# Performance work log

Measured on AMD Instinct MI355X. Metric: run time of the kernel, lower is better.

## Reference

```python
import jax, jax.numpy as jnp
from jax import lax

D_MODEL = 1024
BATCH = 2
SEQ = 8192
DEPTH = 2

GRID_W = 64
CTX_LEN = 256
N_EVEN = (DEPTH + 1) // 2
N_ODD = DEPTH // 2
N_MOD = 6
EPS = 1e-6
NEG = -1e30
D_LRU = D_MODEL // 2
LRU_HEADS = 8
LRU_HEAD_DIM = D_LRU // LRU_HEADS
LRU_C = 8.0
CONV_A_W = 4
D_SC = D_MODEL // 2
CONV_B_W = 3
RC_IN_WIDTH = 2 * D_LRU + 3 * D_SC
HEAD_DIM = 64
N_Q_HEADS = D_MODEL // HEAD_DIM
N_KV_HEADS = 4
GQA_GROUP = N_Q_HEADS // N_KV_HEADS
D_Q = N_Q_HEADS * HEAD_DIM
D_KV = N_KV_HEADS * HEAD_DIM
WINDOW = 128
BLOCK = 128
ROPE_BASE = 10000.0
ROPE_FREQS = HEAD_DIM // 4
D_FF = -(-8 * D_MODEL // (3 * 256)) * 256


def rmsnorm(x, g):
    x32 = x.astype(jnp.float32)
    y = x32 * lax.rsqrt(jnp.mean(x32 * x32, axis=-1, keepdims=True) + EPS)
    return (y * g.astype(jnp.float32)).astype(x.dtype)


def modulate(h, shift, scale):
    return h * (1 + scale) + shift


def swiglu(h, w_in, w_out):
    g, u = jnp.split(h @ w_in, 2, axis=-1)
    return (jax.nn.silu(g) * u) @ w_out


def depthwise_conv(x, w, pad):
    return lax.conv_general_dilated(
        x, w[:, None, :], window_strides=(1,), padding=[pad],
        dimension_numbers=('NWC', 'WIO', 'NWC'), feature_group_count=x.shape[-1])


def block_diag(x, w, b):
    B_, T, _ = x.shape
    xh = x.reshape(B_, T, LRU_HEADS, LRU_HEAD_DIM)
    return (jnp.einsum('bthi,hij->bthj', xh, w) + b).reshape(B_, T, D_LRU)


def rglru_coeffs(xc, r_w, r_b, i_w, i_b, lam):
    r = jax.nn.sigmoid(block_diag(xc, r_w, r_b).astype(jnp.float32))
    ig = jax.nn.sigmoid(block_diag(xc, i_w, i_b).astype(jnp.float32))
    log_a = -LRU_C * r * jax.nn.softplus(-lam.astype(jnp.float32))
    a = jnp.exp(log_a)
    mult = jnp.sqrt(jnp.maximum(-jnp.expm1(2.0 * log_a), 1e-12))
    return a, mult * ig * xc.astype(jnp.float32)


def _lin_combine(left, right):
    a_l, b_l = left
    a_r, b_r = right
    return a_r * a_l, a_r * b_l + b_r


def linear_scan(a, b, h0):
    a_cum, b_cum = lax.associative_scan(_lin_combine, (a, b), axis=1)
    h = a_cum * h0[:, None, :] + b_cum
    return h, h[:, -1]


def bidir_rglru(xc_c, xc_l, r_w, r_b, i_w, i_b, lam):
    outs_c, outs_l = [], []
    for d in range(2):
        ac, bc = rglru_coeffs(xc_c, r_w[d], r_b[d], i_w[d], i_b[d], lam[d])
        al, bl = rglru_coeffs(xc_l, r_w[d], r_b[d], i_w[d], i_b[d], lam[d])
        if d == 1:
            ac, bc, al, bl = (jnp.flip(t, axis=1) for t in (ac, bc, al, bl))
        hc, hc_last = linear_scan(ac, bc, jnp.zeros_like(ac[:, 0]))
        hl, _ = linear_scan(al, bl, hc_last)
        if d == 1:
            hc, hl = jnp.flip(hc, axis=1), jnp.flip(hl, axis=1)
        outs_c.append(hc)
        outs_l.append(hl)
    return outs_c[0] + outs_c[1], outs_l[0] + outs_l[1]


def rc_mixer(hc, hl, w_in, conv_a_w, conv_a_b, r_w, r_b, i_w, i_b, lam, conv_b_w, w_out, ctx_out):
    splits = [D_LRU, 2 * D_LRU, 2 * D_LRU + D_SC, 2 * D_LRU + 2 * D_SC]
    xa_c, ga_c, bg_c, cg_c, v_c = jnp.split(hc @ w_in, splits, axis=-1)
    xa_l, ga_l, bg_l, cg_l, v_l = jnp.split(hl @ w_in, splits, axis=-1)
    xa_c = depthwise_conv(xa_c, conv_a_w, (2, 1)) + conv_a_b
    xa_l = depthwise_conv(xa_l, conv_a_w, (2, 1)) + conv_a_b
    hsum_c, hsum_l = bidir_rglru(xa_c, xa_l, r_w, r_b, i_w, i_b, lam)

    def merge(hsum, ga, bg, cg, v):
        ya = hsum.astype(ga.dtype) * jax.nn.gelu(ga)
        yb = bg * depthwise_conv(cg * v, conv_b_w, (1, 1))
        return jnp.concatenate([ya, yb], axis=-1) @ w_out

    yl = merge(hsum_l, ga_l, bg_l, cg_l, v_l)
    yc = merge(hsum_c, ga_c, bg_c, cg_c, v_c) if ctx_out else None
    return yc, yl


def rope_2d(x, cos, sin):
    S = x.shape[1]
    bshape = (1, S) + (1,) * (x.ndim - 3) + (2, ROPE_FREQS)
    c, s = cos.reshape(bshape), sin.reshape(bshape)
    xr = x.reshape(x.shape[:-1] + (2, 2, ROPE_FREQS))
    x1, x2 = xr[..., 0, :], xr[..., 1, :]
    out = jnp.stack([x1 * c - x2 * s, x2 * c + x1 * s], axis=-2)
    return out.reshape(x.shape)


def attn_mixer(hc, hl, w_qkv, sink, w_out, cos, sin, ctx_out):
    B_, S, _ = hl.shape
    T = hc.shape[1]
    nb = S // BLOCK
    scale = HEAD_DIM ** -0.5

    def qkv(h):
        L = h.shape[1]
        q, k, v = jnp.split(h @ w_qkv, [D_Q, D_Q + D_KV], axis=-1)
        return (q.reshape(B_, L, N_KV_HEADS, GQA_GROUP, HEAD_DIM),
                k.reshape(B_, L, N_KV_HEADS, HEAD_DIM),
                v.reshape(B_, L, N_KV_HEADS, HEAD_DIM))

    ql, kl, vl = qkv(hl)
    qc, kc, vc = qkv(hc)
    ql, kl = rope_2d(ql, cos, sin), rope_2d(kl, cos, sin)
    sink32 = sink.astype(jnp.float32).reshape(N_KV_HEADS, GQA_GROUP, 1, 1)

    qb = ql.reshape(B_, nb, BLOCK, N_KV_HEADS, GQA_GROUP, HEAD_DIM) * scale

    def band(t):
        tb = t.reshape(B_, nb, BLOCK, N_KV_HEADS, HEAD_DIM)
        tp = jnp.pad(tb, ((0, 0), (1, 1), (0, 0), (0, 0), (0, 0)))
        return jnp.concatenate([tp[:, :-2], tp[:, 1:-1], tp[:, 2:]], axis=2)

    kw, vw = band(kl), band(vl)
    qi = jnp.arange(BLOCK)[:, None]
    kj = jnp.arange(3 * BLOCK)[None, :]
    in_window = jnp.abs(kj - BLOCK - qi) <= WINDOW
    kblk = jnp.arange(nb)[:, None] + (jnp.arange(3 * BLOCK) // BLOCK)[None, :] - 1
    valid = (kblk >= 0) & (kblk < nb)
    mask = in_window[None] & valid[:, None, :]

    s_win = jnp.einsum('bnqhgd,bnkhd->bnhgqk', qb, kw).astype(jnp.float32)
    s_win = jnp.where(mask[None, :, None, None], s_win, NEG)
    s_ctx = jnp.einsum('bnqhgd,bchd->bnhgqc', qb, kc).astype(jnp.float32)
    m = jnp.maximum(jnp.maximum(s_win.max(-1, keepdims=True), s_ctx.max(-1, keepdims=True)), sink32)
    e_win = jnp.exp(s_win - m)
    e_ctx = jnp.exp(s_ctx - m)
    denom = e_win.sum(-1, keepdims=True) + e_ctx.sum(-1, keepdims=True) + jnp.exp(sink32 - m)
    o = (jnp.einsum('bnhgqk,bnkhd->bnhgqd', e_win.astype(vl.dtype), vw)
         + jnp.einsum('bnhgqc,bchd->bnhgqd', e_ctx.astype(vl.dtype), vc))
    o = (o / denom.astype(o.dtype)).transpose(0, 1, 4, 2, 3, 5).reshape(B_, S, D_Q)
    yl = o @ w_out

    yc = None
    if ctx_out:
        sc = jnp.einsum('bihgd,bjhd->bhgij', qc * scale, kc).astype(jnp.float32)
        mc = jnp.maximum(sc.max(-1, keepdims=True), sink32)
        ec = jnp.exp(sc - mc)
        dc = ec.sum(-1, keepdims=True) + jnp.exp(sink32 - mc)
        oc = jnp.einsum('bhgij,bjhd->bhgid', ec.astype(vc.dtype), vc) / dc.astype(vc.dtype)
        yc = oc.transpose(0, 3, 1, 2, 4).reshape(B_, T, D_Q) @ w_out
    return yc, yl


def setup_inputs(seed: int = 0) -> dict:
    key = jax.random.key(seed)
    ks = iter(jax.random.split(key, 40))
    D = D_MODEL

    def nrm(shape, scale):
        return jax.random.normal(next(ks), shape, jnp.float32) * scale

    a_c = jax.random.uniform(next(ks), (N_EVEN, 2, D_LRU), jnp.float32, minval=0.9, maxval=0.999)
    sig = a_c ** (1.0 / LRU_C)
    rc_lambda = jnp.log(sig) - jnp.log1p(-sig)
    return {
        "x": nrm((BATCH, SEQ, D), 1.0),
        "c": nrm((BATCH, D), 1.0),
        "ctx": nrm((BATCH, CTX_LEN, D), 1.0),
        "c_ctx": nrm((D,), 1.0),
        "ada_w": nrm((DEPTH, D, N_MOD * D), 0.5 * D ** -0.5),
        "ada_b": nrm((DEPTH, N_MOD * D), 0.02),
        "norm_mix_g": 1.0 + nrm((DEPTH, D), 0.05),
        "norm_ffn_g": 1.0 + nrm((DEPTH, D), 0.05),
        "norm_final_g": 1.0 + nrm((D,), 0.05),
        "ffn_w_in": nrm((DEPTH, D, 2 * D_FF), D ** -0.5),
        "ffn_w_out": nrm((DEPTH, D_FF, D), D_FF ** -0.5),
        "rc_w_in": nrm((N_EVEN, D, RC_IN_WIDTH), D ** -0.5),
        "rc_conv_a_w": nrm((N_EVEN, CONV_A_W, D_LRU), CONV_A_W ** -0.5),
        "rc_conv_a_b": nrm((N_EVEN, D_LRU), 0.02),
        "rc_gate_r_w": nrm((N_EVEN, 2, LRU_HEADS, LRU_HEAD_DIM, LRU_HEAD_DIM), LRU_HEAD_DIM ** -0.5),
        "rc_gate_r_b": nrm((N_EVEN, 2, LRU_HEADS, LRU_HEAD_DIM), 0.02),
        "rc_gate_i_w": nrm((N_EVEN, 2, LRU_HEADS, LRU_HEAD_DIM, LRU_HEAD_DIM), LRU_HEAD_DIM ** -0.5),
        "rc_gate_i_b": nrm((N_EVEN, 2, LRU_HEADS, LRU_HEAD_DIM), 0.02),
        "rc_lambda": rc_lambda,
        "rc_conv_b_w": nrm((N_EVEN, CONV_B_W, D_SC), CONV_B_W ** -0.5),
        "rc_w_out": nrm((N_EVEN, D_LRU + D_SC, D), (D_LRU + D_SC) ** -0.5),
        "at_w_qkv": nrm((N_ODD, D, D_Q + 2 * D_KV), D ** -0.5),
        "at_sink": nrm((N_ODD, N_Q_HEADS), 0.5),
        "at_w_out": nrm((N_ODD, D_Q, D), D_Q ** -0.5),
    }


def reference(x, c, ctx, c_ctx, ada_w, ada_b, norm_mix_g, norm_ffn_g, norm_final_g,
              ffn_w_in, ffn_w_out, rc_w_in, rc_conv_a_w, rc_conv_a_b, rc_gate_r_w, rc_gate_r_b,
              rc_gate_i_w, rc_gate_i_b, rc_lambda, rc_conv_b_w, rc_w_out,
              at_w_qkv, at_sink, at_w_out):
    S = x.shape[1]
    ROWS = S // GRID_W
    row = jnp.repeat(jnp.arange(ROWS), GRID_W).astype(jnp.float32)
    col = jnp.tile(jnp.arange(GRID_W), ROWS).astype(jnp.float32)
    inv_freq = ROPE_BASE ** (-jnp.arange(ROPE_FREQS, dtype=jnp.float32) / ROPE_FREQS)
    ang = jnp.stack([row[:, None] * inv_freq, col[:, None] * inv_freq], axis=1)
    cos, sin = jnp.cos(ang).astype(x.dtype), jnp.sin(ang).astype(x.dtype)

    silu_c = jax.nn.silu(c)
    silu_cc = jax.nn.silu(c_ctx)
    xl, xc = x, ctx
    for i in range(DEPTH):
        last = i == DEPTH - 1
        j = i // 2
        mod_l = jnp.split((silu_c @ ada_w[i] + ada_b[i])[:, None, :], N_MOD, axis=-1)
        mod_c = jnp.split(silu_cc @ ada_w[i] + ada_b[i], N_MOD, axis=-1)
        sh1_l, sc1_l, g1_l, sh2_l, sc2_l, g2_l = mod_l
        sh1_c, sc1_c, g1_c, sh2_c, sc2_c, g2_c = mod_c

        hl = modulate(rmsnorm(xl, norm_mix_g[i]), sh1_l, sc1_l)
        hc = modulate(rmsnorm(xc, norm_mix_g[i]), sh1_c, sc1_c)
        if i % 2 == 0:
            yc, yl = rc_mixer(hc, hl, rc_w_in[j], rc_conv_a_w[j], rc_conv_a_b[j],
                              rc_gate_r_w[j], rc_gate_r_b[j], rc_gate_i_w[j], rc_gate_i_b[j],
                              rc_lambda[j], rc_conv_b_w[j], rc_w_out[j], not last)
        else:
            yc, yl = attn_mixer(hc, hl, at_w_qkv[j], at_sink[j], at_w_out[j], cos, sin, not last)

        xl = xl + g1_l * yl
        hl = modulate(rmsnorm(xl, norm_ffn_g[i]), sh2_l, sc2_l)
        xl = xl + g2_l * swiglu(hl, ffn_w_in[i], ffn_w_out[i])
        if not last:
            xc = xc + g1_c * yc
            hc = modulate(rmsnorm(xc, norm_ffn_g[i]), sh2_c, sc2_c)
            xc = xc + g2_c * swiglu(hc, ffn_w_in[i], ffn_w_out[i])
    return rmsnorm(xl, norm_final_g)
```

## Files before the change

### kernel.hip

```cpp
#include <hip/hip_runtime.h>
#include <hip/hip_cooperative_groups.h>
#include <cstdio>
#include <cstdint>
namespace cg = cooperative_groups;
namespace pg8 {
#define PG8_LAS __attribute__((address_space(3)))
typedef unsigned short bf16_t;
typedef short bf16x8 __attribute__((ext_vector_type(8)));
typedef float f32x4 __attribute__((ext_vector_type(4)));
typedef unsigned u32x4 __attribute__((ext_vector_type(4)));
constexpr int BM = 256, BK = 64, HALF = 128, HTB = HALF * BK * 2  , STAGE_BYTES = 8 * HTB, NXCD = 8, WGM = 8;

__host__ __device__ __forceinline__ int lds_byte(int r, int c) { const int st = (r >> 4) * 2 + (c >> 5), rr = r & 15, cc = c & 31, ob = rr * 64 + cc * 2; return st * 1024 + (ob ^ (((ob >> 9) & 1) << 5)); }
__host__ __device__ __forceinline__ void stage_rc(int b, int& R, int& C) { const int st = b / 1024, sb = b % 1024, swz = sb ^ (((sb >> 9) & 1) << 5); R = (st >> 1) * 16 + swz / 64; C = (st & 1) * 32 + (swz % 64) / 2; }
__host__ __device__ __forceinline__ int perm32(int rho) { const int n = rho >> 4, i = rho & 15; return 8 * (i >> 2) + 4 * n + (i & 3); }

struct Unit { int pm, pn, ord; };
struct Gemm { const bf16_t* A; const bf16_t* Bt; int M, N, K, ld; };

struct StaticOrder {
    int nM, nN, nwg, G, c;
    __host__ __device__ void init(int M, int N, int G_, int c_) { nM = M / BM; nN = N / BM; nwg = nM * nN; G = G_; c = c_; }
    __host__ __device__ bool next(int i, Unit& u) const {
        const long L = (long)i * G + c; if (L >= nwg) return false;
// ... 281 lines not shown
        const float* bp = bias + bs * NQKV + u.pn * 256 + cc;
        f32x4 bv[2][2];
#pragma unroll
        for (int bj = 0; bj < 2; ++bj)
#pragma unroll
            for (int n = 0; n < 2; ++n) bv[bj][n] = *(const f32x4*)(bp + bj * 128 + n * 16);
#pragma unroll
        for (int ai = 0; ai < 2; ++ai)
#pragma unroll
            for (int m = 0; m < 4; ++m) { const int r = u.pm * 256 + ai * 128 + wr * 64 + m * 16 + fr;
                const float rs = row_rstd(lds, u.ord, ai * 128 + wr * 64 + m * 16 + fr);
                const int s = r & (SEQ - 1); const int pos = ax ? (s & 63) : (s >> 6);
                f32x4 c4 = (f32x4){1.f, 1.f, 1.f, 1.f}, s4 = (f32x4){0.f, 0.f, 0.f, 0.f};
                if (rope_on) { c4 = *(const f32x4*)(ropec + pos * 16 + 4 * fq); s4 = *(const f32x4*)(ropes + pos * 16 + 4 * fq); }
                bf16* p = dst + (size_t)r * ld + cc;
#pragma unroll
                for (int bj = 0; bj < 2; ++bj) { const f32x4 x1 = acc[ai][bj][m][0] * rs + bv[bj][0], x2 = acc[ai][bj][m][1] * rs + bv[bj][1];
                    const f32x4 o1 = (x1 * c4 - x2 * s4) * scale, o2 = (x2 * c4 + x1 * s4) * scale;
                    *(u32x2*)(p + bj * 128) = pack4(o1); *(u32x2*)(p + bj * 128 + 16) = pack4(o2); } }
    }
};

DI void transpose_item(const float* W, int ldN, bf16* WT, int K, int k0, int src_n0, int dst_n0, LAS float* scr, int lane) {
#pragma unroll 8
    for (int i = 0; i < 32; ++i) { const int kk = 2 * i + (lane >> 5); scr[kk * 33 + (lane & 31)] = W[(size_t)(k0 + kk) * ldN + src_n0 + (lane & 31)]; }
    asm volatile("s_waitcnt lgkmcnt(0)" ::: "memory");
    const int c = lane & 7;
#pragma unroll
    for (int j = 0; j < 4; ++j) { const int n = (lane >> 3) + 8 * j; const LAS float* s = scr + (8 * c) * 33 + n;
        u32x4 o; o.x = pk2(s[0 * 33], s[1 * 33]); o.y = pk2(s[2 * 33], s[3 * 33]); o.z = pk2(s[4 * 33], s[5 * 33]); o.w = pk2(s[6 * 33], s[7 * 33]);
        *(u32x4*)(WT + (size_t)(dst_n0 + n) * K + k0 + 8 * c) = o; }
    asm volatile("s_waitcnt lgkmcnt(0)" ::: "memory");
}
DI void mat_item(int r, const float* W, int K, int N, bf16* WT, bool remap, LAS float* scr, int lane) {
    const int nblk = N / 32, kb = r / nblk, nb = r % nblk; const int dst_n0 = 32 * nb; int src_n0 = dst_n0;
    if (remap) { const int pn = dst_n0 >> 8, w = dst_n0 & 255; src_n0 = (w < 128) ? 128 * pn + w : DFF + 128 * pn + (w - 128); }
    transpose_item(W, N, WT, K, 64 * kb, src_n0, dst_n0, scr, lane);
}
DI void prologue(const Args& a, LAS unsigned char* lds, int tid, int lane, int wave) {
    unsigned char* ws = a.ws;
    {
        LAS float* scr = (LAS float*)(lds + wave * 16384);
        const int gw = blockIdx.x * NWAVES + wave, NGW = gridDim.x * NWAVES;
        constexpr int I0 = 16 * 80, I1 = 16 * 32, I2 = 16 * 176, I4 = 44 * 32, I6 = 16 * 48, I7 = 16 * 32;
        constexpr int NITEMS = I0 + I1 + 2 * I2 + 2 * I4 + I6 + I7;
        for (int it = gw; it < NITEMS; it += NGW) {
            int r = it;
            if (r < I0) { mat_item(r, a.in[11], 1024, RCW, (bf16*)(ws + WS_WRCIN), false, scr, lane); continue; } r -= I0;
// ... 21 lines not shown
        for (int idx = gt; idx < 2 * DLRU; idx += NT) sp8[idx] = -8.0f * log1pf(expf(-a.in[18][idx]));
        float* rc = (float*)(ws + WS_ROPEC); float* rs = (float*)(ws + WS_ROPES);
        for (int idx = gt; idx < 2048; idx += NT) {
            const int pos = idx >> 4, f = idx & 15;
            const float inv = (float)exp2(-(double)f * (13.287712379549449 / 16.0));
            const float ang = (float)pos * inv;
            double x = (double)ang; const double n = rint(x * 0.15915494309189535); x -= n * 6.283185307179586476925;
            const double x2 = x * x; double cs = 1.0, sn = 1.0;
            { double t = 1.0, s = 1.0;
              for (int i = 1; i <= 14; ++i) { t *= -x2 / (double)((2 * i - 1) * (2 * i)); s += t; } cs = s; }
            { double t = 1.0, s = 1.0;
              for (int i = 1; i <= 14; ++i) { t *= -x2 / (double)((2 * i) * (2 * i + 1)); s += t; } sn = s * x; }
            rc[idx] = (float)cs; rs[idx] = (float)sn;
        }
    }
    {
        LAS float* red = (LAS float*)lds;
        float* MOD = (float*)(ws + WS_MOD);
        for (int it = blockIdx.x; it < 192; it += gridDim.x) {
            __syncthreads();
            const int l = it / 96, n0 = (it % 96) * 64, cl = lane & 15, ksub = lane >> 4;
            f32x4 a0 = {0.f, 0.f, 0.f, 0.f}, a1 = a0, a2 = a0;
            const float* wbase = a.in[4] + (size_t)l * 1024 * 6144 + n0 + 4 * cl;
#pragma unroll 8
            for (int i = 0; i < 32; ++i) { const int k = 128 * wave + 4 * i + ksub;
                const f32x4 w = *(const f32x4*)(wbase + (size_t)k * 6144);
                const float s0 = siluf_(a.in[1][k]), s1 = siluf_(a.in[1][1024 + k]), s2 = siluf_(a.in[3][k]);
                a0 += w * s0; a1 += w * s1; a2 += w * s2; }
#pragma unroll
            for (int j = 0; j < 4; ++j) { a0[j] += __shfl_xor(a0[j], 16); a0[j] += __shfl_xor(a0[j], 32); a1[j] += __shfl_xor(a1[j], 16); a1[j] += __shfl_xor(a1[j], 32); a2[j] += __shfl_xor(a2[j], 16); a2[j] += __shfl_xor(a2[j], 32); }
            if (ksub == 0) {
#pragma unroll
                for (int j = 0; j < 4; ++j) { red[(wave * 3 + 0) * 64 + 4 * cl + j] = a0[j]; red[(wave * 3 + 1) * 64 + 4 * cl + j] = a1[j]; red[(wave * 3 + 2) * 64 + 4 * cl + j] = a2[j]; } }
            __syncthreads();
            if (tid < 192) { const int bs = tid >> 6, col = tid & 63; float s = a.in[5][l * 6144 + n0 + col];
#pragma unroll
                for (int w = 0; w < 8; ++w) s += red[(w * 3 + bs) * 64 + col];
                MOD[(size_t)(l * 3 + bs) * 6144 + n0 + col] = s; }
        }
        __syncthreads();
    }
}

DI void norm_mod_phase(const float* srcL, const float* srcC, int nrows, const float* g, const float* mod, int shk, int sck, bf16* dst, int wave, int lane) {
    const int gw = blockIdx.x * NWAVES + wave, NGW = gridDim.x * NWAVES;
    for (int row = gw; row < nrows; row += NGW) {
        const float* src = row < ML ? srcL + (size_t)row * DM : srcC + (size_t)(row - ML) * DM;
// ... 31 lines not shown
    for (int idx = gt; idx < 9 * 1024; idx += NT) { const int c = idx & 1023, bs = (idx >> 10) % 3, which = idx / 3072;
        const float g = which == 0 ? a.in[7][c] : (which == 1 ? a.in[6][DM + c] : a.in[7][DM + c]);
        const float sc = MOD[(size_t)((which == 0 ? 0 : 1) * 3 + bs) * 6144 + (which == 1 ? 1 : 4) * 1024 + c];
        GM[idx] = g * (1.0f + sc); }
    const int gw = blockIdx.x * NWAVES + wave, NGW = gridDim.x * NWAVES;
    for (int it = gw; it < 2 * DFF + NQKV + 2 * DFF; it += NGW) {
        int which, n; if (it < 2 * DFF) { which = 0; n = it; } else if (it < 2 * DFF + NQKV) { which = 1; n = it - 2 * DFF; } else { which = 2; n = it - 2 * DFF - NQKV; }
        const bf16* Bt = (const bf16*)(ws + (which == 0 ? WS_WFIN0 : (which == 1 ? WS_WQKV : WS_WFIN1))) + (size_t)n * DM + 16 * lane;
        const int N = which == 1 ? NQKV : 2 * DFF;
        const float* shb = MOD + (size_t)((which == 0 ? 0 : 1) * 3) * 6144 + (which == 1 ? 0 : 3) * 1024 + 16 * lane;
        const u32x4 w0 = *(const u32x4*)Bt, w1 = *(const u32x4*)(Bt + 8);
        const f32x4 wv[4] = {unpack4((u32x2){w0.x, w0.y}), unpack4((u32x2){w0.z, w0.w}), unpack4((u32x2){w1.x, w1.y}), unpack4((u32x2){w1.z, w1.w})};
        float acc[3];
#pragma unroll
        for (int bs = 0; bs < 3; ++bs) { float s_ = 0.f;
#pragma unroll
            for (int q = 0; q < 4; ++q) { const f32x4 sh = *(const f32x4*)(shb + bs * 6144 + 4 * q); s_ += (wv[q][0] * sh[0] + wv[q][1] * sh[1]) + (wv[q][2] * sh[2] + wv[q][3] * sh[3]); }
            acc[bs] = wave_sum(s_); }
        if (lane == 0) { float* o = BV + (size_t)which * 3 * (2 * DFF) + n; o[0] = acc[0]; o[N] = acc[1]; o[2 * N] = acc[2]; }
    }
}

constexpr int RG_UNITS = NB * NCH * 8;
DI float* rg_bcum_ptr(const Args& a, int unit) { return unit < 4096 ? a.out + (size_t)unit * 4096 : (float*)(a.ws + WS_BTAIL) + (size_t)(unit - 4096) * 4096; }
template <int CTRL, int RMASK> DI float dppf(float oldv, float v) {
    return __builtin_bit_cast(float, __builtin_amdgcn_update_dpp(__builtin_bit_cast(int, oldv), __builtin_bit_cast(int, v), CTRL, RMASK, 0xf, false));
}
#define RG_SCAN_STEP(CTRL, RMASK) do { _Pragma("unroll") for (int r = 0; r < 16; ++r) { const float am = aR[r], bm = aI[r]; \
        const float ap = dppf<CTRL, RMASK>(1.0f, am), bp = dppf<CTRL, RMASK>(0.0f, bm); aR[r] = am * ap; aI[r] = __builtin_fmaf(am, bp, bm); } } while (0)
template <int D, int MT_> DI void rg1_quarter(const float (&xc)[2][16], const bf16x8 (&xb)[4], const LAS unsigned char* gwl, const LAS float* pv,
                                              float* acum, float* bcum, float* SUMA, float* SUMB, int lane, size_t sbase) {
    const int hi = lane >> 5;
    f32x16 aR, aI;
#pragma unroll
    for (int i = 0; i < 16; ++i) { aR[i] = 0.f; aI[i] = 0.f; }
#pragma unroll
    for (int ks = 0; ks < 4; ++ks) {
        const bf16x8 wr_ = *(const LAS bf16x8*)(gwl + ((((D * 2 + 0) * 2 + MT_) * 4 + ks) * 64 + lane) * 16);
        const bf16x8 wi_ = *(const LAS bf16x8*)(gwl + ((((D * 2 + 1) * 2 + MT_) * 4 + ks) * 64 + lane) * 16);
        aR = __builtin_amdgcn_mfma_f32_32x32x16_bf16(wr_, xb[ks], aR, 0, 0, 0);
        aI = __builtin_amdgcn_mfma_f32_32x32x16_bf16(wi_, xb[ks], aI, 0, 0, 0);
    }
#pragma unroll
    for (int rq = 0; rq < 4; ++rq) {
        const int c0 = 32 * MT_ + 8 * rq + 4 * hi;
        const f32x4 rb4 = *(const LAS f32x4*)(pv + 320 + D * 64 + c0), ib4 = *(const LAS f32x4*)(pv + 448 + D * 64 + c0), lm4 = *(const LAS f32x4*)(pv + 576 + D * 64 + c0);
#pragma unroll
        for (int j = 0; j < 4; ++j) { const int r = 4 * rq + j;
            const float rr = __builtin_amdgcn_rcpf(1.0f + __builtin_amdgcn_exp2f(__builtin_fmaf(aR[r], -LOG2E, rb4[j])));
            const float ii = __builtin_amdgcn_rcpf(1.0f + __builtin_amdgcn_exp2f(__builtin_fmaf(aI[r], -LOG2E, ib4[j])));
            const float av = __builtin_amdgcn_exp2f(rr * lm4[j]);
            const float mult = __builtin_amdgcn_sqrtf(fmaxf(__builtin_fmaf(-av, av, 1.0f), 1e-12f));
            aR[r] = av; aI[r] = mult * ii * xc[MT_][r]; }
    }
    if (D == 1) {
#pragma unroll
        for (int r = 0; r < 16; ++r) { aR[r] = __shfl_xor(aR[r], 31); aI[r] = __shfl_xor(aI[r], 31); }
    }
    RG_SCAN_STEP(0x111, 0xf);
    RG_SCAN_STEP(0x112, 0xf);
    RG_SCAN_STEP(0x114, 0xf);
    RG_SCAN_STEP(0x118, 0xf);
    RG_SCAN_STEP(0x142, 0xa);
#pragma unroll
    for (int rq = 0; rq < 4; ++rq) {
        *(f32x4*)(acum + ((D * 2 + MT_) * 4 + rq) * 256 + lane * 4) = (f32x4){aR[4 * rq], aR[4 * rq + 1], aR[4 * rq + 2], aR[4 * rq + 3]};
        *(f32x4*)(bcum + ((D * 2 + MT_) * 4 + rq) * 256 + lane * 4) = (f32x4){aI[4 * rq], aI[4 * rq + 1], aI[4 * rq + 2], aI[4 * rq + 3]};
    }
    if ((lane & 31) == 31) {
#pragma unroll
        for (int rq = 0; rq < 4; ++rq) { const int c0 = 32 * MT_ + 8 * rq + 4 * hi;
            *(f32x4*)(SUMA + sbase + D * DLRU + c0) = (f32x4){aR[4 * rq], aR[4 * rq + 1], aR[4 * rq + 2], aR[4 * rq + 3]};
            *(f32x4*)(SUMB + sbase + D * DLRU + c0) = (f32x4){aI[4 * rq], aI[4 * rq + 1], aI[4 * rq + 2], aI[4 * rq + 3]}; }
    }
}
template <int QMASK> DI void rg1_unit(const Args& a, const LAS unsigned char* gwl, const LAS float* pv, int cb, int head, int lane_in) {
    unsigned char* ws = a.ws;
    const bf16* U = (const bf16*)(ws + WS_R1);
    float* SUMA = (float*)(ws + WS_SUMA); float* SUMB = (float*)(ws + WS_SUMB);
    int lane_o = lane_in; asm volatile("" : "+v"(lane_o));
    const int lane = lane_o, tok = lane & 31, hi = lane >> 5;
    const int gc = cb >> 1, b = cb & 1, unit = cb * 8 + head;
    const bool lat = gc < 256;
    const int ts0 = lat ? gc * 32 : (gc - 256) * 32, len = lat ? SEQ : CTX, rowbase = lat ? b * SEQ : ML + b * CTX;
    const int ts = ts0 + tok;
    u32x2 tap[8][4];
#pragma unroll
    for (int k = 0; k < 4; ++k) { const int tt = ts - 2 + k; const bool ok = (tt >= 0) && (tt < len); const int ttc = ok ? tt : ts;
        const bf16* up = U + (size_t)(rowbase + ttc) * RCW + head * 64 + 4 * hi;
#pragma unroll
        for (int q = 0; q < 8; ++q) { u32x2 v = *(const u32x2*)(up + 8 * q); if (!ok) { v.x = 0u; v.y = 0u; } tap[q][k] = v; } }
    float xc[2][16];
#pragma unroll
    for (int q = 0; q < 8; ++q) {
        f32x4 acc = *(const LAS f32x4*)(pv + 256 + 8 * q + 4 * hi);
#pragma unroll
        for (int k = 0; k < 4; ++k) acc += *(const LAS f32x4*)(pv + k * 64 + 8 * q + 4 * hi) * unpack4(tap[q][k]);
#pragma unroll
        for (int j = 0; j < 4; ++j) xc[q >> 2][4 * (q & 3) + j] = acc[j];
    }
    bf16x8 xb[4];
#pragma unroll
    for (int ks = 0; ks < 4; ++ks) { const int mt = ks >> 1, r0 = 8 * (ks & 1);
        u32x4 p; p.x = pk2(xc[mt][r0], xc[mt][r0 + 1]); p.y = pk2(xc[mt][r0 + 2], xc[mt][r0 + 3]); p.z = pk2(xc[mt][r0 + 4], xc[mt][r0 + 5]); p.w = pk2(xc[mt][r0 + 6], xc[mt][r0 + 7]);
        xb[ks] = __builtin_bit_cast(bf16x8, p); }
    float* acum = (float*)(ws + WS_X) + (size_t)unit * 4096; float* bcum = rg_bcum_ptr(a, unit);
    const size_t sbase = ((size_t)(b * NCH + gc) * 2) * DLRU + head * 64;
    if (QMASK & 1) { rg1_quarter<0, 0>(xc, xb, gwl, pv, acum, bcum, SUMA, SUMB, lane, sbase); asm volatile("" ::: "memory"); }
    if (QMASK & 2) { rg1_quarter<0, 1>(xc, xb, gwl, pv, acum, bcum, SUMA, SUMB, lane, sbase); asm volatile("" ::: "memory"); }
    if (QMASK & 4) { rg1_quarter<1, 0>(xc, xb, gwl, pv, acum, bcum, SUMA, SUMB, lane, sbase); asm volatile("" ::: "memory"); }
    if (QMASK & 8) { rg1_quarter<1, 1>(xc, xb, gwl, pv, acum, bcum, SUMA, SUMB, lane, sbase); asm volatile("" ::: "memory"); }
}
DI void rg1_phase(const Args& a, LAS unsigned char* lds, int tid, int lane, int wave) {
    unsigned char* ws = a.ws;
    const int head = blockIdx.x & 7, nbh = ((int)gridDim.x - head + 7) >> 3;
    const int wslot = (blockIdx.x >> 3) * NWAVES + wave, NWS = nbh * NWAVES;
    LAS unsigned char* gwl = lds; LAS float* pv = (LAS float*)(lds + 32768);
    {
        const bf16* GW = (const bf16*)(ws + WS_GW);
#pragma unroll
        for (int i = 0; i < 4; ++i) { const int idx16 = tid + 512 * i, dg = idx16 >> 9;
            *(LAS u32x4*)(gwl + idx16 * 16) = *(const u32x4*)(GW + (size_t)(dg * 8 + head) * 4096 + (idx16 & 511) * 8); }
        for (int t = tid; t < 704; t += 512) { const int c = t & 63; float v;
            if (t < 256) v = a.in[12][(t >> 6) * DLRU + head * 64 + c];
            else if (t < 320) v = a.in[13][head * 64 + c];
            else if (t < 448) v = -LOG2E * a.in[15][((t - 320) >> 6) * DLRU + head * 64 + c];
            else if (t < 576) v = -LOG2E * a.in[17][((t - 448) >> 6) * DLRU + head * 64 + c];
            else v = LOG2E * ((const float*)(ws + WS_SP8))[((t - 576) >> 6) * DLRU + head * 64 + c];
            pv[t] = v; }
// ... 22 lines not shown
        __syncthreads();
        sh[(seg * 64 + c) * 2] = A; sh[(seg * 64 + c) * 2 + 1] = B;
        __syncthreads();
        float h = 0.f;
        for (int s = 0; s < seg; ++s) h = sh[(s * 64 + c) * 2] * h + sh[(s * 64 + c) * 2 + 1];
#pragma unroll
        for (int i = 0; i < 33; ++i) { const int st = seg * 33 + i; const int gc = d == 0 ? (st + 256) % NCH : (NCH - 1 - st);
            const unsigned idx = (unsigned)(((b * NCH + gc) * 2 + d) * DLRU + head * 64); ho[idx] = h; h = av[i] * h + bv[i]; }
    }
    __syncthreads();
}
DI void rg3_phase(const Args& a, int wave, int lane_in) {
    unsigned char* ws = a.ws;
    const bf16* U = (const bf16*)(ws + WS_R1);
    const float* HIN = (const float*)(ws + WS_HIN);
    bf16* Y = (bf16*)(ws + WS_HB);
    const int gw = blockIdx.x * NWAVES + wave, NGW = gridDim.x * NWAVES;
    for (int hu = gw; hu < 2 * RG_UNITS; hu += NGW) {
        int lane_o = lane_in; asm volatile("" : "+v"(lane_o));
        const int lane = lane_o, tok = lane & 31, hi = lane >> 5;
        const int mt = hu & 1, unit = hu >> 1, head = unit & 7, cb = unit >> 3, gc = cb >> 1, b = cb & 1;
        const bool lat = gc < 256;
        const int row = (lat ? b * SEQ + gc * 32 : ML + b * CTX + (gc - 256) * 32) + tok;
        const float* acum = (const float*)(ws + WS_X) + (size_t)unit * 4096 + mt * 1024 + lane * 4; const float* bcum = rg_bcum_ptr(a, unit) + mt * 1024 + lane * 4;
        const float* hin = HIN + ((size_t)(b * NCH + gc) * 2) * DLRU + head * 64 + 32 * mt + 4 * hi;
        f32x4 A4[2][4], B4[2][4], H4[2][4];
#pragma unroll
        for (int d = 0; d < 2; ++d)
#pragma unroll
            for (int rq = 0; rq < 4; ++rq) { A4[d][rq] = *(const f32x4*)(acum + d * 2048 + rq * 256); B4[d][rq] = *(const f32x4*)(bcum + d * 2048 + rq * 256);
                H4[d][rq] = *(const f32x4*)(hin + d * DLRU + 8 * rq); }
        u32x2 gau[4];
#pragma unroll
        for (int rq = 0; rq < 4; ++rq) gau[rq] = *(const u32x2*)(U + (size_t)row * RCW + DLRU + head * 64 + 32 * mt + 8 * rq + 4 * hi);
#pragma unroll
        for (int rq = 0; rq < 4; ++rq) { const f32x4 ga = unpack4(gau[rq]); f32x4 y;
#pragma unroll
            for (int j = 0; j < 4; ++j) { const float h0 = __builtin_fmaf(A4[0][rq][j], H4[0][rq][j], B4[0][rq][j]), h1 = __builtin_fmaf(A4[1][rq][j], H4[1][rq][j], B4[1][rq][j]);
                y[j] = (h0 + __shfl_xor(h1, 31)) * gelu_tanh(ga[j]); }
            *(u32x2*)(Y + (size_t)row * DM + head * 64 + 32 * mt + 8 * rq + 4 * hi) = pack4(y); }
    }
}
DI void sc_phase(const Args& a, int wave, int lane) {
    unsigned char* ws = a.ws;
    const bf16* U = (const bf16*)(ws + WS_R1);
    bf16* Y = (bf16*)(ws + WS_HB);
    const float* convB = a.in[19];
    const int gw = blockIdx.x * NWAVES + wave, NGW = gridDim.x * NWAVES;
    f32x4 w[3][2];
#pragma unroll
    for (int k = 0; k < 3; ++k) { w[k][0] = *(const f32x4*)(convB + k * DLRU + 8 * lane); w[k][1] = *(const f32x4*)(convB + k * DLRU + 8 * lane + 4); }
    for (int tile = gw; tile < MT / 8; tile += NGW) {
        const int row0 = tile * 8;
// ... 214 lines not shown
    DI void done(const pg8::Unit& u) const { if (u.pm >= 64) { __threadfence(); if (lane == 0) __hip_atomic_fetch_add(cnt, 1u, __ATOMIC_RELAXED, __HIP_MEMORY_SCOPE_AGENT); } }
};
struct OneUnit {
    int pm, pn;
    DI bool next(int i, pg8::Unit& u) const { if (i) return false; u.pm = pm; u.pn = pn; return true; }
    DI void a_ready(const pg8::Unit&) const {}
    DI void done(const pg8::Unit&) const {}
};
struct EpiPartial {
    static constexpr bool PERM = false, AFTER_DRAIN = false;
    float* P;
    DI void operator()(const f32x4 (&acc)[2][2][4][2], const pg8::Unit& u, int wr, int wc, int fr, int fq) const {
        const int col0 = u.pn * 256 + wc * 32 + 4 * fq;
#pragma unroll
        for (int ai = 0; ai < 2; ++ai)
#pragma unroll
            for (int m = 0; m < 4; ++m) { float* op = P + (size_t)(u.pm * 256 + ai * 128 + wr * 64 + m * 16 + fr) * DM + col0;
#pragma unroll
                for (int bj = 0; bj < 2; ++bj)
#pragma unroll
                    for (int n = 0; n < 2; ++n) *(f32x4*)(op + bj * 128 + n * 16) = acc[ai][bj][m][n]; }
    }
};
DI void ctx_ffn_finish(const Args& a, int wave, int lane) {
    unsigned char* ws = a.ws;
    const int rc = blockIdx.x * NWAVES + wave;
    if (rc >= MC || blockIdx.x * NWAVES >= MC + NWAVES) return;
    const float* P = (const float*)(ws + WS_PART) + (size_t)rc * DM; float* X = (float*)(ws + WS_X) + (size_t)(ML + rc) * DM;
    const float* gate = (const float*)(ws + WS_MOD) + (size_t)2 * 6144 + 5 * 1024; const float* gm = (const float*)(ws + WS_GM) + 3072 + 2 * 1024;
    bf16* hb = (bf16*)(ws + WS_HB) + (size_t)(ML + rc) * DM; float* ssp = (float*)(ws + WS_SSP) + (size_t)(ML + rc) * 16;
    float ss = 0.f;
#pragma unroll
    for (int j = 0; j < 4; ++j) { const int c = 4 * (lane + 64 * j);
        const f32x4 p0 = *(const f32x4*)(P + c), p1 = *(const f32x4*)(P + (size_t)MC * DM + c), p2 = *(const f32x4*)(P + (size_t)2 * MC * DM + c), p3 = *(const f32x4*)(P + (size_t)3 * MC * DM + c);
        const f32x4 xn = *(const f32x4*)(X + c) + *(const f32x4*)(gate + c) * (((p0 + p1) + p2) + p3);
        *(f32x4*)(X + c) = xn; ss += (xn[0] * xn[0] + xn[1] * xn[1]) + (xn[2] * xn[2] + xn[3] * xn[3]);
        *(u32x2*)(hb + c) = pack4(xn * *(const f32x4*)(gm + c)); }
    ss = wave_sum(ss);
    if (lane < 16) ssp[lane] = lane == 0 ? ss : 0.f;
}

constexpr int N_PHASES = 18;
__global__ void __launch_bounds__(NWAVES * 64, 2) fwd_kernel(Args a) {
    extern __shared__ __attribute__((aligned(16))) unsigned char lds_raw[];
    LAS unsigned char* lds = (LAS unsigned char*)lds_raw;
    cg::grid_group grid = cg::this_grid();
    const int tid = threadIdx.x, lane = tid & 63, wave = __builtin_amdgcn_readfirstlane(tid >> 6);
    unsigned char* ws = a.ws;
    const int lo = a.ph_lo, hi = a.ph_hi, G = gridDim.x, bx = blockIdx.x;
#ifndef PHASE_MASK
#define PHASE_MASK 0x3ffff
#endif
#define IN(k) (((PHASE_MASK >> (k)) & 1) && lo <= (k) && (k) < hi)
    {
        if (tid < 64) ((LAS unsigned*)(lds + 131072))[tid] = 0u;
        __syncthreads();
    }
    XcdBarrier bar = xcd_barrier_post((unsigned*)(ws + WS_CTL), (volatile LAS unsigned*)(lds + 131072 + 64));
    if (a.ph_lo < 0) grid.sync();
#define GSYNC() xcd_barrier(bar)
#define SEAM(k) do { if (IN(k) && (k) + 1 < hi) GSYNC(); } while (0)
#ifndef RPT_MASK
#define RPT_MASK 0
#endif
#ifndef RPT_N
#define RPT_N 1
#endif
#ifndef EXTRA_SYNCS
#define EXTRA_SYNCS 0
#endif
#define PHASE(k, ...) do { if (IN(k)) { __VA_ARGS__; if ((RPT_MASK >> (k)) & 1) { for (int rp_ = 0; rp_ < RPT_N; ++rp_) { GSYNC(); __VA_ARGS__; } } } SEAM(k); } while (0)
    bf16* HB = (bf16*)(ws + WS_HB); float* X = (float*)(ws + WS_X);
    bf16* U = (bf16*)(ws + WS_R1); bf16* FH = (bf16*)(ws + WS_R1);
    const float* MOD = (const float*)(ws + WS_MOD); const float* GM = (const float*)(ws + WS_GM); const float* BV = (const float*)(ws + WS_BV); float* SSP = (float*)(ws + WS_SSP);
    const float* xin = a.in[0]; const float* ctxin = a.in[2];

    PHASE(0, prologue(a, lds, tid, lane, wave););
    PHASE(1, norm_mod_phase(xin, ctxin, MT, a.in[6], MOD, 0, 1, HB, wave, lane); aux_phase(a, tid, wave, lane););
    PHASE(2, pg8::Gemm g{HB, (const bf16*)(ws + WS_WRCIN), MT, RCW, DM}; pg8::StaticOrder S; S.init(MT, RCW, G, bx);
        EpiStore E{U, RCW}; pg8::gemm_phase<EpiStore, pg8::StaticOrder, true, true>(lds, g, S, E););
    PHASE(3, rg1_phase(a, lds, tid, lane, wave););
    PHASE(4, rg_carry_phase(a, lds, wave, lane); sc_phase(a, wave, lane););
    PHASE(5, rg3_phase(a, wave, lane););
    PHASE(6, pg8::Gemm g{HB, (const bf16*)(ws + WS_WRCOUT), MT, DM, DM}; pg8::StaticOrder S; S.init(MT, DM, G, bx);
        EpiResid E{xin, ctxin, X, MOD + 2 * 1024, (bf16*)a.out, GM, SSP}; pg8::gemm_phase<EpiResid, pg8::StaticOrder, true, true>(lds, g, S, E););
    PHASE(8, pg8::Gemm g{(const bf16*)a.out, (const bf16*)(ws + WS_WFIN0), MT, 2 * DFF, DM, 0}; CtxFirstOrder S{G, bx, lane, (unsigned*)(ws + WS_CTL) + CTL_CTXCNT};
        rstd_table(lds, SSP, S, tid); EpiSwiGLU E{FH, DFF, lds, BV}; pg8::gemm_phase<EpiSwiGLU, CtxFirstOrder, true, true>(lds, g, S, E);
        {
            const int nfull = (FIN_CTX_UNITS + FIN_LAT_UNITS) % G, su = bx - nfull;
            if (nfull != 0 && G - nfull >= 32 && su >= 0 && su < 32) {
                if (tid == 0) { unsigned* cnt = (unsigned*)(ws + WS_CTL) + CTL_CTXCNT; unsigned sp = 0;
                    while (__hip_atomic_load(cnt, __ATOMIC_RELAXED, __HIP_MEMORY_SCOPE_AGENT) < 8u * FIN_CTX_UNITS) { __builtin_amdgcn_s_sleep(2); if (++sp > (1u << 22)) break; }
                    __builtin_amdgcn_fence(__ATOMIC_ACQUIRE, "agent"); asm volatile("s_waitcnt vmcnt(0)" ::: "memory"); }
                __syncthreads();
                const int sl = su & 3, cu_ = su >> 2, k0 = sl < 2 ? sl * 768 : 1536 + (sl - 2) * 640, klen = sl < 2 ? 768 : 640;
                pg8::Gemm g2{FH + (size_t)ML * DFF + k0, (const bf16*)(ws + WS_WFOUT0) + k0, MC, DM, klen, DFF}; OneUnit S2{cu_ >> 2, cu_ & 3};
                EpiPartial E2{(float*)(ws + WS_PART) + (size_t)sl * MC * DM}; pg8::gemm_phase<EpiPartial, OneUnit, true, true>(lds, g2, S2, E2);
            }
        });
    PHASE(9, const int nfull9 = (FIN_CTX_UNITS + FIN_LAT_UNITS) % G; const bool split9 = nfull9 != 0 && G - nfull9 >= 32;
        if (split9) { ctx_ffn_finish(a, wave, lane);
            pg8::Gemm g{FH, (const bf16*)(ws + WS_WFOUT0), ML, DM, DFF, 0}; pg8::StaticOrder S; S.init(ML, DM, G, bx);
            EpiResid E{X, X + (size_t)ML * DM, X, MOD + 5 * 1024, HB, GM + 3072, SSP}; pg8::gemm_phase<EpiResid, pg8::StaticOrder, true, true>(lds, g, S, E); }
        else { pg8::Gemm g{FH, (const bf16*)(ws + WS_WFOUT0), MT, DM, DFF, 0}; pg8::StaticOrder S; S.init(MT, DM, G, bx);
            EpiResid E{X, X + (size_t)ML * DM, X, MOD + 5 * 1024, HB, GM + 3072, SSP}; pg8::gemm_phase<EpiResid, pg8::StaticOrder, true, true>(lds, g, S, E); });
    const float* MOD1 = MOD + 3 * 6144;
    PHASE(11, pg8::Gemm g{HB, (const bf16*)(ws + WS_WQKV), MT, NQKV, DM}; pg8::StaticOrder S; S.init(MT, NQKV, G, bx);
        EpiQKV E{(bf16*)(ws + WS_Q), (bf16*)(ws + WS_KV), (const float*)(ws + WS_ROPEC), (const float*)(ws + WS_ROPES), lds, BV + 3 * 2 * DFF}; rstd_table(lds, SSP, S, tid);
        pg8::gemm_phase<EpiQKV, pg8::StaticOrder, true, true>(lds, g, S, E););
    PHASE(12, attn_phase(a, lds, tid, lane, wave););
    PHASE(13, pg8::Gemm g{(const bf16*)(ws + WS_O), (const bf16*)(ws + WS_WAOUT), ML, DM, DM}; pg8::StaticOrder S; S.init(ML, DM, G, bx);
        EpiResid E{X, X + (size_t)ML * DM, X, MOD1 + 2 * 1024, HB, GM + 2 * 3072, SSP}; pg8::gemm_phase<EpiResid, pg8::StaticOrder, true, true>(lds, g, S, E););
    PHASE(15, pg8::Gemm g{HB, (const bf16*)(ws + WS_WFIN1), ML, 2 * DFF, DM}; pg8::StaticOrder S; S.init(ML, 2 * DFF, G, bx);
        rstd_table(lds, SSP, S, tid); EpiSwiGLU E{FH, DFF, lds, BV + 2 * 3 * 2 * DFF}; pg8::gemm_phase<EpiSwiGLU, pg8::StaticOrder, true, true>(lds, g, S, E););
    PHASE(16, pg8::Gemm g{FH, (const bf16*)(ws + WS_WFOUT1), ML, DM, DFF}; pg8::StaticOrder S; S.init(ML, DM, G, bx);
        EpiResid E{X, X + (size_t)ML * DM, X, MOD1 + 5 * 1024, nullptr, nullptr, nullptr}; pg8::gemm_phase<EpiResid, pg8::StaticOrder, true, true>(lds, g, S, E););
    PHASE(17, final_norm_phase(X, a.in[8], a.out, wave, lane););
    for (int es_ = 0; es_ < EXTRA_SYNCS; ++es_) GSYNC();
#undef IN
#undef SEAM
}

#ifndef MK_MULTI
#define MK_MULTI 0
// ... 27 lines not shown
```

Measured before the change: 1.229 ms.

## Split context rows of RC output GEMM into K-slices, store scan cumulants in fp16

When the grid has 256 blocks, phase 6 runs the latent output projection as before. The context rows are computed separately by 32 blocks as K-split partial GEMMs, and other blocks wait on an atomic counter, then reduce the partials and finish the residual and norm for those rows. This is meant to stop the small context tail from leaving a ragged last wave of GEMM tiles. RG-LRU scan cumulants (acum and bcum) are now stored as fp16 instead of fp32, halving that traffic at the cost of precision in the carry reconstruction. The weight transpose loads are batched into registers before the LDS stores, and the mod-projection loop unroll goes from 8 to 16.

Result: faster. 1.203 ms (-2.1%).

```diff
diff --git a/kernel.hip b/kernel.hip
--- a/kernel.hip
+++ b/kernel.hip
@@ -327,8 +327,11 @@
 };
 
 DI void transpose_item(const float* W, int ldN, bf16* WT, int K, int k0, int src_n0, int dst_n0, LAS float* scr, int lane) {
-#pragma unroll 8
-    for (int i = 0; i < 32; ++i) { const int kk = 2 * i + (lane >> 5); scr[kk * 33 + (lane & 31)] = W[(size_t)(k0 + kk) * ldN + src_n0 + (lane & 31)]; }
+    float tv[32];
+#pragma unroll
+    for (int i = 0; i < 32; ++i) tv[i] = W[(size_t)(k0 + 2 * i + (lane >> 5)) * ldN + src_n0 + (lane & 31)];
+#pragma unroll
+    for (int i = 0; i < 32; ++i) scr[(2 * i + (lane >> 5)) * 33 + (lane & 31)] = tv[i];
     asm volatile("s_waitcnt lgkmcnt(0)" ::: "memory");
     const int c = lane & 7;
 #pragma unroll
@@ -396,7 +399,7 @@
             const int l = it / 96, n0 = (it % 96) * 64, cl = lane & 15, ksub = lane >> 4;
             f32x4 a0 = {0.f, 0.f, 0.f, 0.f}, a1 = a0, a2 = a0;
             const float* wbase = a.in[4] + (size_t)l * 1024 * 6144 + n0 + 4 * cl;
-#pragma unroll 8
+#pragma unroll 16
             for (int i = 0; i < 32; ++i) { const int k = 128 * wave + 4 * i + ksub;
                 const f32x4 w = *(const f32x4*)(wbase + (size_t)k * 6144);
                 const float s0 = siluf_(a.in[1][k]), s1 = siluf_(a.in[1][1024 + k]), s2 = siluf_(a.in[3][k]);
@@ -474,14 +477,18 @@
 }
 
 constexpr int RG_UNITS = NB * NCH * 8;
-DI float* rg_bcum_ptr(const Args& a, int unit) { return unit < 4096 ? a.out + (size_t)unit * 4096 : (float*)(a.ws + WS_BTAIL) + (size_t)(unit - 4096) * 4096; }
+typedef _Float16 f16x4_t __attribute__((ext_vector_type(4)));
+DI u32x2 pack4h(f32x4 v) { f16x4_t h = __builtin_convertvector(v, f16x4_t); return __builtin_bit_cast(u32x2, h); }
+DI f32x4 unpack4h(u32x2 u) { return __builtin_convertvector(__builtin_bit_cast(f16x4_t, u), f32x4); }
+DI unsigned short* rg_acum_ptr(const Args& a, int unit) { return (unsigned short*)(a.ws + WS_X) + (size_t)unit * 4096; }
+DI unsigned short* rg_bcum_ptr(const Args& a, int unit) { return (unsigned short*)a.out + (size_t)unit * 4096; }
 template <int CTRL, int RMASK> DI float dppf(float oldv, float v) {
     return __builtin_bit_cast(float, __builtin_amdgcn_update_dpp(__builtin_bit_cast(int, oldv), __builtin_bit_cast(int, v), CTRL, RMASK, 0xf, false));
 }
 #define RG_SCAN_STEP(CTRL, RMASK) do { _Pragma("unroll") for (int r = 0; r < 16; ++r) { const float am = aR[r], bm = aI[r]; \
         const float ap = dppf<CTRL, RMASK>(1.0f, am), bp = dppf<CTRL, RMASK>(0.0f, bm); aR[r] = am * ap; aI[r] = __builtin_fmaf(am, bp, bm); } } while (0)
 template <int D, int MT_> DI void rg1_quarter(const float (&xc)[2][16], const bf16x8 (&xb)[4], const LAS unsigned char* gwl, const LAS float* pv,
-                                              float* acum, float* bcum, float* SUMA, float* SUMB, int lane, size_t sbase) {
+                                              unsigned short* acum, unsigned short* bcum, float* SUMA, float* SUMB, int lane, size_t sbase) {
     const int hi = lane >> 5;
     f32x16 aR, aI;
 #pragma unroll
@@ -516,8 +523,8 @@
     RG_SCAN_STEP(0x142, 0xa);
 #pragma unroll
     for (int rq = 0; rq < 4; ++rq) {
-        *(f32x4*)(acum + ((D * 2 + MT_) * 4 + rq) * 256 + lane * 4) = (f32x4){aR[4 * rq], aR[4 * rq + 1], aR[4 * rq + 2], aR[4 * rq + 3]};
-        *(f32x4*)(bcum + ((D * 2 + MT_) * 4 + rq) * 256 + lane * 4) = (f32x4){aI[4 * rq], aI[4 * rq + 1], aI[4 * rq + 2], aI[4 * rq + 3]};
+        *(u32x2*)(acum + ((D * 2 + MT_) * 4 + rq) * 256 + lane * 4) = pack4h((f32x4){aR[4 * rq], aR[4 * rq + 1], aR[4 * rq + 2], aR[4 * rq + 3]});
+        *(u32x2*)(bcum + ((D * 2 + MT_) * 4 + rq) * 256 + lane * 4) = pack4h((f32x4){aI[4 * rq], aI[4 * rq + 1], aI[4 * rq + 2], aI[4 * rq + 3]});
     }
     if ((lane & 31) == 31) {
 #pragma unroll
@@ -556,7 +563,7 @@
     for (int ks = 0; ks < 4; ++ks) { const int mt = ks >> 1, r0 = 8 * (ks & 1);
         u32x4 p; p.x = pk2(xc[mt][r0], xc[mt][r0 + 1]); p.y = pk2(xc[mt][r0 + 2], xc[mt][r0 + 3]); p.z = pk2(xc[mt][r0 + 4], xc[mt][r0 + 5]); p.w = pk2(xc[mt][r0 + 6], xc[mt][r0 + 7]);
         xb[ks] = __builtin_bit_cast(bf16x8, p); }
-    float* acum = (float*)(ws + WS_X) + (size_t)unit * 4096; float* bcum = rg_bcum_ptr(a, unit);
+    unsigned short* acum = rg_acum_ptr(a, unit); unsigned short* bcum = rg_bcum_ptr(a, unit);
     const size_t sbase = ((size_t)(b * NCH + gc) * 2) * DLRU + head * 64;
     if (QMASK & 1) { rg1_quarter<0, 0>(xc, xb, gwl, pv, acum, bcum, SUMA, SUMB, lane, sbase); asm volatile("" ::: "memory"); }
     if (QMASK & 2) { rg1_quarter<0, 1>(xc, xb, gwl, pv, acum, bcum, SUMA, SUMB, lane, sbase); asm volatile("" ::: "memory"); }
@@ -625,13 +632,13 @@
         const int mt = hu & 1, unit = hu >> 1, head = unit & 7, cb = unit >> 3, gc = cb >> 1, b = cb & 1;
         const bool lat = gc < 256;
         const int row = (lat ? b * SEQ + gc * 32 : ML + b * CTX + (gc - 256) * 32) + tok;
-        const float* acum = (const float*)(ws + WS_X) + (size_t)unit * 4096 + mt * 1024 + lane * 4; const float* bcum = rg_bcum_ptr(a, unit) + mt * 1024 + lane * 4;
+        const unsigned short* acum = rg_acum_ptr(a, unit) + mt * 1024 + lane * 4; const unsigned short* bcum = rg_bcum_ptr(a, unit) + mt * 1024 + lane * 4;
         const float* hin = HIN + ((size_t)(b * NCH + gc) * 2) * DLRU + head * 64 + 32 * mt + 4 * hi;
         f32x4 A4[2][4], B4[2][4], H4[2][4];
 #pragma unroll
         for (int d = 0; d < 2; ++d)
 #pragma unroll
-            for (int rq = 0; rq < 4; ++rq) { A4[d][rq] = *(const f32x4*)(acum + d * 2048 + rq * 256); B4[d][rq] = *(const f32x4*)(bcum + d * 2048 + rq * 256);
+            for (int rq = 0; rq < 4; ++rq) { A4[d][rq] = unpack4h(*(const u32x2*)(acum + d * 2048 + rq * 256)); B4[d][rq] = unpack4h(*(const u32x2*)(bcum + d * 2048 + rq * 256));
                 H4[d][rq] = *(const f32x4*)(hin + d * DLRU + 8 * rq); }
         u32x2 gau[4];
 #pragma unroll
@@ -892,22 +899,31 @@
                     for (int n = 0; n < 2; ++n) *(f32x4*)(op + bj * 128 + n * 16) = acc[ai][bj][m][n]; }
     }
 };
-DI void ctx_ffn_finish(const Args& a, int wave, int lane) {
+DI void ctx_finish_row(const Args& a, int rc, int lane, const float* base, const float* gate, const float* gm, bf16* hbn) {
     unsigned char* ws = a.ws;
-    const int rc = blockIdx.x * NWAVES + wave;
-    if (rc >= MC || blockIdx.x * NWAVES >= MC + NWAVES) return;
     const float* P = (const float*)(ws + WS_PART) + (size_t)rc * DM; float* X = (float*)(ws + WS_X) + (size_t)(ML + rc) * DM;
-    const float* gate = (const float*)(ws + WS_MOD) + (size_t)2 * 6144 + 5 * 1024; const float* gm = (const float*)(ws + WS_GM) + 3072 + 2 * 1024;
-    bf16* hb = (bf16*)(ws + WS_HB) + (size_t)(ML + rc) * DM; float* ssp = (float*)(ws + WS_SSP) + (size_t)(ML + rc) * 16;
+    const float* bp = base + (size_t)rc * DM; bf16* hb = hbn + (size_t)(ML + rc) * DM; float* ssp = (float*)(ws + WS_SSP) + (size_t)(ML + rc) * 16;
     float ss = 0.f;
 #pragma unroll
     for (int j = 0; j < 4; ++j) { const int c = 4 * (lane + 64 * j);
         const f32x4 p0 = *(const f32x4*)(P + c), p1 = *(const f32x4*)(P + (size_t)MC * DM + c), p2 = *(const f32x4*)(P + (size_t)2 * MC * DM + c), p3 = *(const f32x4*)(P + (size_t)3 * MC * DM + c);
-        const f32x4 xn = *(const f32x4*)(X + c) + *(const f32x4*)(gate + c) * (((p0 + p1) + p2) + p3);
+        const f32x4 xn = *(const f32x4*)(bp + c) + *(const f32x4*)(gate + c) * (((p0 + p1) + p2) + p3);
         *(f32x4*)(X + c) = xn; ss += (xn[0] * xn[0] + xn[1] * xn[1]) + (xn[2] * xn[2] + xn[3] * xn[3]);
         *(u32x2*)(hb + c) = pack4(xn * *(const f32x4*)(gm + c)); }
     ss = wave_sum(ss);
     if (lane < 16) ssp[lane] = lane == 0 ? ss : 0.f;
+}
+struct OneUnitCounted {
+    int pm, pn, lane; unsigned* cnt;
+    DI bool next(int i, pg8::Unit& u) const { if (i) return false; u.pm = pm; u.pn = pn; return true; }
+    DI void a_ready(const pg8::Unit&) const {}
+    DI void done(const pg8::Unit&) const { __threadfence(); if (lane == 0) __hip_atomic_fetch_add(cnt, 1u, __ATOMIC_RELAXED, __HIP_MEMORY_SCOPE_AGENT); }
+};
+DI void wait_count(unsigned* cnt, unsigned want, int tid) {
+    if (tid == 0) { unsigned sp = 0;
+        while (__hip_atomic_load(cnt, __ATOMIC_RELAXED, __HIP_MEMORY_SCOPE_AGENT) < want) { __builtin_amdgcn_s_sleep(2); if (++sp > (1u << 22)) break; }
+        __builtin_amdgcn_fence(__ATOMIC_ACQUIRE, "agent"); asm volatile("s_waitcnt vmcnt(0)" ::: "memory"); }
+    __syncthreads();
 }
 
 constexpr int N_PHASES = 18;
@@ -939,7 +955,7 @@
 #ifndef EXTRA_SYNCS
 #define EXTRA_SYNCS 0
 #endif
-#define PHASE(k, ...) do { if (IN(k)) { __VA_ARGS__; if ((RPT_MASK >> (k)) & 1) { for (int rp_ = 0; rp_ < RPT_N; ++rp_) { GSYNC(); __VA_ARGS__; } } } SEAM(k); } while (0)
+#define PHASE(k, ...) do { if (IN(k)) { _Pragma("nounroll") for (int rp_ = 0; rp_ <= ((((RPT_MASK) >> (k)) & 1) ? (RPT_N) : 0); ++rp_) { if (rp_) GSYNC(); __VA_ARGS__; } } SEAM(k); } while (0)
     bf16* HB = (bf16*)(ws + WS_HB); float* X = (float*)(ws + WS_X);
     bf16* U = (bf16*)(ws + WS_R1); bf16* FH = (bf16*)(ws + WS_R1);
     const float* MOD = (const float*)(ws + WS_MOD); const float* GM = (const float*)(ws + WS_GM); const float* BV = (const float*)(ws + WS_BV); float* SSP = (float*)(ws + WS_SSP);
@@ -952,24 +968,31 @@
     PHASE(3, rg1_phase(a, lds, tid, lane, wave););
     PHASE(4, rg_carry_phase(a, lds, wave, lane); sc_phase(a, wave, lane););
     PHASE(5, rg3_phase(a, wave, lane););
-    PHASE(6, pg8::Gemm g{HB, (const bf16*)(ws + WS_WRCOUT), MT, DM, DM}; pg8::StaticOrder S; S.init(MT, DM, G, bx);
-        EpiResid E{xin, ctxin, X, MOD + 2 * 1024, (bf16*)a.out, GM, SSP}; pg8::gemm_phase<EpiResid, pg8::StaticOrder, true, true>(lds, g, S, E););
+    PHASE(6, const bool split6 = (G == 256);
+        if (split6) {
+            { pg8::Gemm g{HB, (const bf16*)(ws + WS_WRCOUT), ML, DM, DM, 0}; pg8::StaticOrder S; S.init(ML, DM, G, bx);
+              EpiResid E{xin, ctxin, X, MOD + 2 * 1024, (bf16*)a.out, GM, SSP}; pg8::gemm_phase<EpiResid, pg8::StaticOrder, true, true>(lds, g, S, E); }
+            unsigned* cnt6 = (unsigned*)(ws + WS_CTL) + CTL_CTXCNT + 64;
+            if (bx < 32) { const int sl = bx & 3, cu_ = bx >> 2;
+                pg8::Gemm g2{HB + (size_t)ML * DM + sl * 256, (const bf16*)(ws + WS_WRCOUT) + sl * 256, MC, DM, 256, DM}; OneUnitCounted S2{cu_ >> 2, cu_ & 3, lane, cnt6};
+                EpiPartial E2{(float*)(ws + WS_PART) + (size_t)sl * MC * DM}; pg8::gemm_phase<EpiPartial, OneUnitCounted, true, true>(lds, g2, S2, E2); }
+            else if (bx < 96) { wait_count(cnt6, 8u * 32u, tid);
+                ctx_finish_row(a, (bx - 32) * NWAVES + wave, lane, ctxin, MOD + (size_t)2 * 6144 + 2 * 1024, GM + 2 * 1024, (bf16*)a.out); }
+        } else { pg8::Gemm g{HB, (const bf16*)(ws + WS_WRCOUT), MT, DM, DM, 0}; pg8::StaticOrder S; S.init(MT, DM, G, bx);
+            EpiResid E{xin, ctxin, X, MOD + 2 * 1024, (bf16*)a.out, GM, SSP}; pg8::gemm_phase<EpiResid, pg8::StaticOrder, true, true>(lds, g, S, E); });
     PHASE(8, pg8::Gemm g{(const bf16*)a.out, (const bf16*)(ws + WS_WFIN0), MT, 2 * DFF, DM, 0}; CtxFirstOrder S{G, bx, lane, (unsigned*)(ws + WS_CTL) + CTL_CTXCNT};
         rstd_table(lds, SSP, S, tid); EpiSwiGLU E{FH, DFF, lds, BV}; pg8::gemm_phase<EpiSwiGLU, CtxFirstOrder, true, true>(lds, g, S, E);
         {
             const int nfull = (FIN_CTX_UNITS + FIN_LAT_UNITS) % G, su = bx - nfull;
             if (nfull != 0 && G - nfull >= 32 && su >= 0 && su < 32) {
-                if (tid == 0) { unsigned* cnt = (unsigned*)(ws + WS_CTL) + CTL_CTXCNT; unsigned sp = 0;
-                    while (__hip_atomic_load(cnt, __ATOMIC_RELAXED, __HIP_MEMORY_SCOPE_AGENT) < 8u * FIN_CTX_UNITS) { __builtin_amdgcn_s_sleep(2); if (++sp > (1u << 22)) break; }
-                    __builtin_amdgcn_fence(__ATOMIC_ACQUIRE, "agent"); asm volatile("s_waitcnt vmcnt(0)" ::: "memory"); }
-                __syncthreads();
+                wait_count((unsigned*)(ws + WS_CTL) + CTL_CTXCNT, 8u * FIN_CTX_UNITS, tid);
                 const int sl = su & 3, cu_ = su >> 2, k0 = sl < 2 ? sl * 768 : 1536 + (sl - 2) * 640, klen = sl < 2 ? 768 : 640;
                 pg8::Gemm g2{FH + (size_t)ML * DFF + k0, (const bf16*)(ws + WS_WFOUT0) + k0, MC, DM, klen, DFF}; OneUnit S2{cu_ >> 2, cu_ & 3};
                 EpiPartial E2{(float*)(ws + WS_PART) + (size_t)sl * MC * DM}; pg8::gemm_phase<EpiPartial, OneUnit, true, true>(lds, g2, S2, E2);
             }
         });
     PHASE(9, const int nfull9 = (FIN_CTX_UNITS + FIN_LAT_UNITS) % G; const bool split9 = nfull9 != 0 && G - nfull9 >= 32;
-        if (split9) { ctx_ffn_finish(a, wave, lane);
+        if (split9) { { const int rc = bx * NWAVES + wave; if (rc < MC) ctx_finish_row(a, rc, lane, X + (size_t)ML * DM, MOD + (size_t)2 * 6144 + 5 * 1024, GM + 3072 + 2 * 1024, HB); }
             pg8::Gemm g{FH, (const bf16*)(ws + WS_WFOUT0), ML, DM, DFF, 0}; pg8::StaticOrder S; S.init(ML, DM, G, bx);
             EpiResid E{X, X + (size_t)ML * DM, X, MOD + 5 * 1024, HB, GM + 3072, SSP}; pg8::gemm_phase<EpiResid, pg8::StaticOrder, true, true>(lds, g, S, E); }
         else { pg8::Gemm g{FH, (const bf16*)(ws + WS_WFOUT0), MT, DM, DFF, 0}; pg8::StaticOrder S; S.init(MT, DM, G, bx);
```
